# Optimization experiments

Measured on AMD Instinct MI355X. Metric: run time of the kernel, lower is better.

## Reference

```python
import math
import jax, jax.numpy as jnp
from jax import lax

D_MODEL = 2048
BATCH = 4
SEQ = 2048
DEPTH = 4

N_EVEN = (DEPTH + 1) // 2
N_ODD = DEPTH // 2
RMS_EPS = 1e-6
ROPE_THETA = 500000.0
NEG_INF = -1e30
MLA_HEADS = 8
MLA_NOPE = 128
MLA_ROPE = 64
MLA_V = 128
Q_LORA = 512
KV_LORA = 256
MLA_QBLOCK = 128
HY_D = 1024
HY_ORDER = 2
HY_SHORT = 3
HY_EMB = 33
HY_FFN = 64
HY_DECAY_PCT_SHORT = 0.3
HY_DECAY_PCT_LONG = 1.5
HY_TARGET = 1e-2
GQA_HEADS = 16
GQA_KV_HEADS = 4
GQA_HEAD_DIM = 128
GQA_ROT = GQA_HEAD_DIM // 4
WINDOW = 128
BAND_BLOCK = 128
D_FF = 4 * D_MODEL
E_IN = Q_LORA + KV_LORA + MLA_ROPE + 3 * HY_D
MIX_EVEN = MLA_HEADS * MLA_V + HY_D
QKV_ODD = (GQA_HEADS + 2 * GQA_KV_HEADS) * GQA_HEAD_DIM


def rms_norm(x, g):
    x32 = x.astype(jnp.float32)
    y = x32 * lax.rsqrt(jnp.mean(x32 * x32, axis=-1, keepdims=True) + RMS_EPS)
    return (y * g.astype(jnp.float32)).astype(x.dtype)


def rotary(x, pos):
    d = x.shape[-1]
    inv = ROPE_THETA ** (-jnp.arange(0, d, 2, dtype=jnp.float32) / d)
    ang = pos[:, None] * inv[None, :]
    cos = jnp.cos(ang)[None, :, None, :]
    sin = jnp.sin(ang)[None, :, None, :]
    x1, x2 = jnp.split(x.astype(jnp.float32), 2, axis=-1)
    return jnp.concatenate([x1 * cos - x2 * sin, x2 * cos + x1 * sin], axis=-1).astype(x.dtype)


def ada_modulation(c, w, b):
    m = jax.nn.silu(c) @ w + b
    shift, scale, gate = jnp.split(m[:, None, :], 3, axis=-1)
    return shift, scale, gate


def mla_attention(q_lat, kv_lat, k_rope, q_norm_g, kv_norm_g, w_uq, w_ukv, pos):
    B, S, _ = q_lat.shape
    q = (rms_norm(q_lat, q_norm_g) @ w_uq).reshape(B, S, MLA_HEADS, MLA_NOPE + MLA_ROPE)
    q_nope, q_rope = q[..., :MLA_NOPE], rotary(q[..., MLA_NOPE:], pos)
    kv = (rms_norm(kv_lat, kv_norm_g) @ w_ukv).reshape(B, S, MLA_HEADS, MLA_NOPE + MLA_V)
    k_nope, v = kv[..., :MLA_NOPE], kv[..., MLA_NOPE:]
    k_rope = rotary(k_rope[:, :, None, :], pos)[:, :, 0, :]
    scale = (MLA_NOPE + MLA_ROPE) ** -0.5
    nb = S // MLA_QBLOCK
    qn_b = q_nope.reshape(B, nb, MLA_QBLOCK, MLA_HEADS, MLA_NOPE).transpose(1, 0, 2, 3, 4)
    qr_b = q_rope.reshape(B, nb, MLA_QBLOCK, MLA_HEADS, MLA_ROPE).transpose(1, 0, 2, 3, 4)

    def block(args):
        qn, qr = args
        s = jnp.einsum('bqhd,bkhd->bhqk', qn, k_nope) + jnp.einsum('bqhr,bkr->bhqk', qr, k_rope)
        p = jax.nn.softmax(s.astype(jnp.float32) * scale, axis=-1).astype(v.dtype)
        return jnp.einsum('bhqk,bkhd->bqhd', p, v)

    o = lax.map(block, (qn_b, qr_b))
    return o.transpose(1, 0, 2, 3, 4).reshape(B, S, MLA_HEADS * MLA_V)


def short_conv(u, w, b):
    S = u.shape[1]
    pad = HY_SHORT // 2
    up = jnp.pad(u, ((0, 0), (pad, pad), (0, 0)))
    y = b
    for j in range(HY_SHORT):
        y = y + up[:, j:j + S] * w[j]
    return y


def hyena_filters(L, w1, b1, w2, b2, w3, b3, freq, w4):
    f32 = jnp.float32
    t = jnp.linspace(0.0, 1.0, L, dtype=f32)[:, None]
    bands = (HY_EMB - 1) // 2
    wpos = 2.0 * math.pi * jnp.arange(L, dtype=f32) / L
    fb = jnp.linspace(1e-4, bands - 1, bands, dtype=f32)
    fw = wpos[:, None] * fb[None, :]
    z = jnp.concatenate([t, jnp.cos(fw), -jnp.sin(fw)], axis=-1)
    fr = freq.astype(f32)
    h = jnp.sin(fr * (z @ w1.astype(f32) + b1.astype(f32)))
    h = jnp.sin(fr * (h @ w2.astype(f32) + b2.astype(f32)))
    h = jnp.sin(fr * (h @ w3.astype(f32) + b3.astype(f32)))
    h = (h @ w4.astype(f32)).reshape(L, HY_ORDER, 2, HY_D)
    max_decay = math.log(HY_TARGET) / HY_DECAY_PCT_SHORT
    min_decay = math.log(HY_TARGET) / HY_DECAY_PCT_LONG
    deltas = jnp.linspace(min_decay, max_decay, HY_D, dtype=f32)
    decay = jnp.exp(-t * jnp.abs(deltas)[None, :])
    h = h * decay[:, None, None, :]
    fwd, bwd = h[:, :, 0], h[:, :, 1]
    k = jnp.concatenate([fwd, jnp.zeros((1, HY_ORDER, HY_D), f32), bwd[:0:-1]], axis=0)
    return k / jnp.sum(jnp.abs(k), axis=0, keepdims=True)


def fft_long_conv(u, k_hat, skip):
    L = u.shape[1]
    u32 = u.astype(jnp.float32)
    u_hat = jnp.fft.rfft(u32, n=2 * L, axis=1)
    y = jnp.fft.irfft(u_hat * k_hat[None], n=2 * L, axis=1)[:, :L]
    return (y + u32 * skip.astype(jnp.float32)).astype(u.dtype)


def hyena_mixer(hy_in, conv_w, conv_b, f_w1, f_b1, f_w2, f_b2, f_w3, f_b3, f_freq, f_w4, hy_skip):
    S = hy_in.shape[1]
    u = short_conv(hy_in, conv_w, conv_b)
    v, x1, x2 = jnp.split(u, 3, axis=-1)
    k = hyena_filters(S, f_w1, f_b1, f_w2, f_b2, f_w3, f_b3, f_freq, f_w4)
    k_hat = jnp.fft.rfft(k, axis=0)
    z = x1 * fft_long_conv(v, k_hat[:, 0], hy_skip[0])
    return x2 * fft_long_conv(z, k_hat[:, 1], hy_skip[1])


def window_gqa(h, w_qkv, sinks, w_o, pos):
    B, S, _ = h.shape
    G = GQA_HEADS // GQA_KV_HEADS
    BB = BAND_BLOCK
    qkv = h @ w_qkv
    q, k, v = jnp.split(qkv, [GQA_HEADS * GQA_HEAD_DIM, (GQA_HEADS + GQA_KV_HEADS) * GQA_HEAD_DIM], axis=-1)
    q = q.reshape(B, S, GQA_HEADS, GQA_HEAD_DIM)
    k = k.reshape(B, S, GQA_KV_HEADS, GQA_HEAD_DIM)
    v = v.reshape(B, S, GQA_KV_HEADS, GQA_HEAD_DIM)
    q = jnp.concatenate([rotary(q[..., :GQA_ROT], pos), q[..., GQA_ROT:]], axis=-1)
    k = jnp.concatenate([rotary(k[..., :GQA_ROT], pos), k[..., GQA_ROT:]], axis=-1)
    nb = S // BB
    q = q.reshape(B, nb, BB, GQA_KV_HEADS, G, GQA_HEAD_DIM)

    def band(t):
        tp = jnp.pad(t, ((0, 0), (BB, BB), (0, 0), (0, 0))).reshape(B, nb + 2, BB, GQA_KV_HEADS, GQA_HEAD_DIM)
        return jnp.concatenate([tp[:, :-2], tp[:, 1:-1], tp[:, 2:]], axis=2)

    kb, vb = band(k), band(v)
    s = jnp.einsum('bnqhgd,bnkhd->bnhgqk', q, kb).astype(jnp.float32) * (GQA_HEAD_DIM ** -0.5)
    qpos = jnp.arange(nb)[:, None] * BB + jnp.arange(BB)[None, :]
    kpos = (jnp.arange(nb)[:, None] - 1) * BB + jnp.arange(3 * BB)[None, :]
    rel = kpos[:, None, :] - qpos[:, :, None]
    valid = (jnp.abs(rel) <= WINDOW) & (kpos[:, None, :] >= 0) & (kpos[:, None, :] < S)
    s = jnp.where(valid[None, :, None, None], s, NEG_INF)
    sink = jnp.broadcast_to(sinks.astype(jnp.float32).reshape(GQA_KV_HEADS, G)[None, None, :, :, None, None],
                            s.shape[:-1] + (1,))
    p = jax.nn.softmax(jnp.concatenate([s, sink], axis=-1), axis=-1)[..., :-1].astype(vb.dtype)
    o = jnp.einsum('bnhgqk,bnkhd->bnqhgd', p, vb).reshape(B, S, GQA_HEADS * GQA_HEAD_DIM)
    return o @ w_o


def setup_inputs(seed: int = 0) -> dict:
    key = jax.random.key(seed)
    ks = iter(jax.random.split(key, 40))
    f32 = jnp.float32

    def nrm(shape, scale):
        return jax.random.normal(next(ks), shape, f32) * scale

    def gain(shape):
        return 1.0 + nrm(shape, 0.01)

    D = D_MODEL
    return {
        "x": nrm((BATCH, SEQ, D), 1.0),
        "c": nrm((BATCH, D), 1.0),
        "ada_mix_w": nrm((DEPTH, D, 3 * D), 0.5 * D ** -0.5),
        "ada_mix_b": nrm((DEPTH, 3 * D), 0.01),
        "norm_mix_g": gain((DEPTH, D)),
        "ada_mlp_w": nrm((DEPTH, D, 3 * D), 0.5 * D ** -0.5),
        "ada_mlp_b": nrm((DEPTH, 3 * D), 0.01),
        "norm_mlp_g": gain((DEPTH, D)),
        "w_mlp_in": nrm((DEPTH, D, D_FF), D ** -0.5),
        "w_mlp_out": nrm((DEPTH, D_FF, D), D_FF ** -0.5),
        "e_w_in": nrm((N_EVEN, D, E_IN), D ** -0.5),
        "e_q_norm_g": gain((N_EVEN, Q_LORA)),
        "e_kv_norm_g": gain((N_EVEN, KV_LORA)),
        "e_w_uq": nrm((N_EVEN, Q_LORA, MLA_HEADS * (MLA_NOPE + MLA_ROPE)), Q_LORA ** -0.5),
        "e_w_ukv": nrm((N_EVEN, KV_LORA, MLA_HEADS * (MLA_NOPE + MLA_V)), KV_LORA ** -0.5),
        "e_conv_w": nrm((N_EVEN, HY_SHORT, 3 * HY_D), HY_SHORT ** -0.5),
        "e_conv_b": nrm((N_EVEN, 3 * HY_D), 0.01),
        "e_f_w1": nrm((N_EVEN, HY_EMB, HY_FFN), HY_EMB ** -0.5),
        "e_f_b1": nrm((N_EVEN, HY_FFN), 0.01),
        "e_f_w2": nrm((N_EVEN, HY_FFN, HY_FFN), HY_FFN ** -0.5),
        "e_f_b2": nrm((N_EVEN, HY_FFN), 0.01),
        "e_f_w3": nrm((N_EVEN, HY_FFN, HY_FFN), HY_FFN ** -0.5),
        "e_f_b3": nrm((N_EVEN, HY_FFN), 0.01),
        "e_f_freq": gain((N_EVEN, HY_FFN)),
        "e_f_w4": nrm((N_EVEN, HY_FFN, HY_ORDER * 2 * HY_D), HY_FFN ** -0.5),
        "e_hy_skip": nrm((N_EVEN, HY_ORDER, HY_D), 0.1),
        "e_w_out": nrm((N_EVEN, MIX_EVEN, D), MIX_EVEN ** -0.5),
        "o_w_qkv": nrm((N_ODD, D, QKV_ODD), D ** -0.5),
        "o_sinks": nrm((N_ODD, GQA_HEADS), 1.0),
        "o_w_o": nrm((N_ODD, GQA_HEADS * GQA_HEAD_DIM, D), (GQA_HEADS * GQA_HEAD_DIM) ** -0.5),
        "final_norm_g": gain((D,)),
    }


def reference(x, c, ada_mix_w, ada_mix_b, norm_mix_g, ada_mlp_w, ada_mlp_b, norm_mlp_g, w_mlp_in, w_mlp_out,
              e_w_in, e_q_norm_g, e_kv_norm_g, e_w_uq, e_w_ukv, e_conv_w, e_conv_b,
              e_f_w1, e_f_b1, e_f_w2, e_f_b2, e_f_w3, e_f_b3, e_f_freq, e_f_w4, e_hy_skip, e_w_out,
              o_w_qkv, o_sinks, o_w_o, final_norm_g):
    S = x.shape[1]
    pos = jnp.arange(S, dtype=jnp.float32)
    split_pts = [Q_LORA, Q_LORA + KV_LORA, Q_LORA + KV_LORA + MLA_ROPE]
    for l in range(DEPTH):
        shift, scale, gate = ada_modulation(c, ada_mix_w[l], ada_mix_b[l])
        h = rms_norm(x, norm_mix_g[l]) * (1.0 + scale) + shift
        if l % 2 == 0:
            i = l // 2
            z = h @ e_w_in[i]
            q_lat, kv_lat, k_rope, hy_in = jnp.split(z, split_pts, axis=-1)
            a = mla_attention(q_lat, kv_lat, k_rope, e_q_norm_g[i], e_kv_norm_g[i], e_w_uq[i], e_w_ukv[i], pos)
            b = hyena_mixer(hy_in, e_conv_w[i], e_conv_b[i], e_f_w1[i], e_f_b1[i], e_f_w2[i], e_f_b2[i],
                            e_f_w3[i], e_f_b3[i], e_f_freq[i], e_f_w4[i], e_hy_skip[i])
            mix = jnp.concatenate([a, b], axis=-1) @ e_w_out[i]
        else:
            i = l // 2
            mix = window_gqa(h, o_w_qkv[i], o_sinks[i], o_w_o[i], pos)
        x = x + gate * mix
        shift, scale, gate = ada_modulation(c, ada_mlp_w[l], ada_mlp_b[l])
        h = rms_norm(x, norm_mlp_g[l]) * (1.0 + scale) + shift
        x = x + gate * (jnp.square(jax.nn.relu(h @ w_mlp_in[l])) @ w_mlp_out[l])
    return rms_norm(x, final_norm_g)
```

## Files before the change

kernel.hip:

```cpp
#include <hip/hip_runtime.h>
#include <cstdio>
#include <cstdint>
#include <cmath>
namespace pg8 {
#define PG8_LAS __attribute__((address_space(3)))
typedef unsigned short bf16_t;
typedef short bf16x8 __attribute__((ext_vector_type(8)));
typedef float f32x4 __attribute__((ext_vector_type(4)));
typedef unsigned u32x4 __attribute__((ext_vector_type(4)));
constexpr int BM = 256, BK = 64, HALF = 128, HTB = HALF * BK * 2  , STAGE_BYTES = 8 * HTB, NXCD = 8, WGM = 8;

__host__ __device__ __forceinline__ int lds_byte(int r, int c) { const int st = (r >> 4) * 2 + (c >> 5), rr = r & 15, cc = c & 31, ob = rr * 64 + cc * 2; return st * 1024 + (ob ^ (((ob >> 9) & 1) << 5)); }
__host__ __device__ __forceinline__ void stage_rc(int b, int& R, int& C) { const int st = b / 1024, sb = b % 1024, swz = sb ^ (((sb >> 9) & 1) << 5); R = (st >> 1) * 16 + swz / 64; C = (st & 1) * 32 + (swz % 64) / 2; }
__host__ __device__ __forceinline__ int perm32(int rho) { const int n = rho >> 4, i = rho & 15; return 8 * (i >> 2) + 4 * n + (i & 3); }

struct Unit { int pm, pn; };
struct Gemm { const bf16_t* A; const bf16_t* Bt; int M, N, K, lda; };

struct StaticOrder {
    int nM, nN, nwg, G, c;
    __host__ __device__ void init(int M, int N, int G_, int c_) { nM = M / BM; nN = N / BM; nwg = nM * nN; G = G_; c = c_; }
    __host__ __device__ bool next(int i, Unit& u) const {
        const long L = (long)i * G + c; if (L >= nwg) return false;
        int wgid = (int)L; { const int q = nwg / NXCD, r = nwg % NXCD, xcd = wgid % NXCD, off = wgid / NXCD; wgid = (xcd < r ? xcd * (q + 1) : r * (q + 1) + (xcd - r) * q) + off; }
        const int nig = WGM * nN, gid = wgid / nig, fm = gid * WGM, gsz = (nM - fm) < WGM ? (nM - fm) : WGM;
        u.pm = fm + ((wgid % nig) % gsz); u.pn = (wgid % nig) / gsz; return true;
    }
    __device__ __forceinline__ void a_ready(const Unit&) const {}
    __device__ __forceinline__ void done(const Unit&) const {}
};

typedef unsigned u32x2 __attribute__((ext_vector_type(2)));
__device__ __forceinline__ unsigned cvt_pk_bf16(float lo, float hi) { unsigned r; asm volatile("v_cvt_pk_bf16_f32 %0, %1, %2" : "=v"(r) : "v"(lo), "v"(hi)); return r; }

template <int ACT> struct EpiBf16 {
    static constexpr bool PERM = true, AFTER_DRAIN = false;
    bf16_t* O; int ldc; const float* rowss; const float* bias; int bstride;
    float inv_n;
    float* sq0; float* sq1;
    const float* rope;
    __device__ __forceinline__ void operator()(const f32x4 (&acc)[2][2][4][2], const Unit& u, int wr, int wc, int fr, int fq) const {
        const int row0 = u.pm * BM + wr * 64 + fr; const int col0 = u.pn * BM + wc * 32 + 8 * fq;
        f32x4 bv[2][2];
        if (rowss) { const float* bp = bias + (size_t)(u.pm >> 3) * bstride + col0;
#pragma unroll
            for (int bj = 0; bj < 2; ++bj) { bv[bj][0] = bias ? *(const f32x4*)(bp + bj * HALF) : (f32x4){0.f, 0.f, 0.f, 0.f}; bv[bj][1] = bias ? *(const f32x4*)(bp + bj * HALF + 4) : (f32x4){0.f, 0.f, 0.f, 0.f}; } }
        float* sqp = nullptr; if (sq0) { if (u.pn < 2) sqp = sq0; else if (u.pn == 2) sqp = sq1; }
        float rr[2][4];
#pragma unroll
        for (int ai = 0; ai < 2; ++ai)
#pragma unroll
            for (int m = 0; m < 4; ++m) rr[ai][m] = rowss ? rowss[row0 + ai * HALF + m * 16] : 1.0f;
#pragma unroll
        for (int ai = 0; ai < 2; ++ai)
#pragma unroll
            for (int m = 0; m < 4; ++m) { float t = __builtin_amdgcn_rsqf(rr[ai][m] * inv_n + 1e-6f); asm volatile("" : "+v"(t)); rr[ai][m] = rowss ? t : 1.0f; }
#pragma unroll
        for (int ai = 0; ai < 2; ++ai)
#pragma unroll
            for (int m = 0; m < 4; ++m) { const int row = row0 + ai * HALF + m * 16; bf16_t* rowp = O + (size_t)row * ldc + col0;
                const float r = rr[ai][m]; float ssq = 0.f;
#pragma unroll
                for (int bj = 0; bj < 2; ++bj) { f32x4 v0 = acc[ai][bj][m][0], v1 = acc[ai][bj][m][1];
// ... 321 lines not shown
      pv_rd<2>(la_, ha_, vb_); \
      asm volatile("s_waitcnt lgkmcnt(8)" ::: "memory"); ATT_SBAR(); \
      pv_mm(o, pa1_, lb_, hb_); if (HASN) { _Pragma("unroll") for (int r = 8; r < 16; ++r) mx_ = fmaxf(mx_, n0[r]); } ATT_SBAR(); \
      pv_rd<3>(lb_, hb_, vb_); \
      asm volatile("s_waitcnt lgkmcnt(8)" ::: "memory"); ATT_SBAR(); \
      pv_mm(o, pa2_, la_, ha_); if (HASN) { _Pragma("unroll") for (int r = 0; r < 8; ++r) mx_ = fmaxf(mx_, n1[r]); } ATT_SBAR(); \
      asm volatile("s_waitcnt lgkmcnt(0)" ::: "memory"); ATT_SBAR(); \
      pv_mm(o, pa3_, lb_, hb_); if (HASN) { _Pragma("unroll") for (int r = 8; r < 16; ++r) mx_ = fmaxf(mx_, n1[r]); ATT_XMAX(mx_); pmn = mx_; } ATT_SBAR(); } \
  } while (0)
  f32x16 a0 = f32x16{}, a1 = f32x16{}, n0, n1; float pm, pmn = 0.f;
  asm volatile("s_waitcnt vmcnt(0) lgkmcnt(0)\n\ts_barrier" ::: "memory");
  if (nT > 2) ATT_DMA(t_lo + 2, 2);
#pragma unroll
  for (int c = 0; c < NQ; ++c) ATT_QKC(a0, a1, lds, c);
  ATT_MASK(a0, a1, t_lo * 64);
  { float mx = a0[0];
#pragma unroll
    for (int r = 1; r < 16; ++r) mx = fmaxf(mx, a0[r]);
#pragma unroll
    for (int r = 0; r < 16; ++r) mx = fmaxf(mx, a1[r]);
    ATT_XMAX(mx); pm = mx; }
  int slot = 0;
  for (int jj = 0; jj + 1 < nT; ++jj) {
    ATT_LAS unsigned char* slc = lds + slot * SLOT; const int ns = slot == 2 ? 0 : slot + 1; ATT_LAS unsigned char* sln = lds + ns * SLOT;
    ATT_STEP(1, slc, sln, (t_lo + jj + 1) * 64);
    a0 = n0; a1 = n1; pm = pmn;
    asm volatile("s_waitcnt vmcnt(0) lgkmcnt(0)\n\ts_barrier" ::: "memory");
    if (jj + 3 < nT) ATT_DMA(t_lo + jj + 3, slot);
    slot = ns;
  }
  { ATT_LAS unsigned char* slc = lds + slot * SLOT; ATT_STEP(0, slc, slc, 0); }
#undef ATT_STEP
#undef ATT_XMAX
#undef ATT_PK4
#undef ATT_MASK
#undef ATT_QKC
  float lt = l_reg; if (MODE == 1) lt += __builtin_amdgcn_exp2f(sinkl2 - m_reg * C);
  if (hi == 0) li_l[r32] = lt; asm volatile("s_waitcnt lgkmcnt(0)" ::: "memory");
  bf16_t* Ow = Os + (size_t)(q0 + rowoff) * 2048 + r32;
#pragma unroll
  for (int r = 0; r < 16; ++r) { const int orow = crow(r, hi); const float rl = 1.0f / li_l[orow];
#pragma unroll
    for (int d0 = 0; d0 < 4; ++d0) { const unsigned w = cvtpk(o[d0][r] * rl, 0.f); Ow[(size_t)orow * 2048 + d0 * 32] = (bf16_t)(w & 0xffffu); } }
#undef ATT_DMA
}
}

namespace hy {
#define HY_LAS __attribute__((address_space(3)))
typedef float f32x2 __attribute__((ext_vector_type(2)));
typedef float f32x4 __attribute__((ext_vector_type(4)));
constexpr int OFF_A = 0, OFF_B = 32768, OFF_TW = 65536, NTWC = 2730, OFF_RED = OFF_TW + 22528, LDS_BYTES = OFF_RED + 256;
__device__ __forceinline__ int sw(int i) { return i ^ ((i >> 4) & 31); }
__host__ __device__ constexpr int twb(int lh) { return 2 * ((4096 - (4 << (lh - 1))) / 3); }
__device__ __forceinline__ float fadd_s(float a, float b) { float r; asm("v_add_f32_e32 %0, %1, %2" : "=v"(r) : "v"(a), "v"(b)); return r; }
__device__ __forceinline__ float fsub_s(float a, float b) { float r; asm("v_sub_f32_e32 %0, %1, %2" : "=v"(r) : "v"(a), "v"(b)); return r; }
__device__ __forceinline__ float fmul_s(float a, float b) { float r; asm("v_mul_f32_e32 %0, %1, %2" : "=v"(r) : "v"(a), "v"(b)); return r; }
__device__ __forceinline__ float ffma_s(float a, float b, float c) { float r; asm("v_fma_f32 %0, %1, %2, %3" : "=v"(r) : "v"(a), "v"(b), "v"(c)); return r; }
__device__ __forceinline__ float fnma_s(float a, float b, float c) { float r; asm("v_fma_f32 %0, -%1, %2, %3" : "=v"(r) : "v"(a), "v"(b), "v"(c)); return r; }
__device__ __forceinline__ f32x2 cadd(f32x2 a, f32x2 b) { return (f32x2){fadd_s(a.x, b.x), fadd_s(a.y, b.y)}; }
__device__ __forceinline__ f32x2 csub(f32x2 a, f32x2 b) { return (f32x2){fsub_s(a.x, b.x), fsub_s(a.y, b.y)}; }
__device__ __forceinline__ f32x2 cmul(f32x2 a, f32x2 b) { return (f32x2){fnma_s(a.y, b.y, fmul_s(a.x, b.x)), ffma_s(a.y, b.x, fmul_s(a.x, b.y))}; }
__device__ __forceinline__ f32x2 cmulc(f32x2 a, f32x2 b) { return (f32x2){ffma_s(a.y, b.y, fmul_s(a.x, b.x)), fnma_s(a.x, b.y, fmul_s(a.y, b.x))}; }
#define HY_SYNC() do { asm volatile("s_waitcnt lgkmcnt(0)" ::: "memory"); __builtin_amdgcn_s_barrier(); asm volatile("" ::: "memory"); } while (0)
__device__ __forceinline__ void r4f(f32x2& x0, f32x2& x1, f32x2& x2, f32x2& x3, f32x2 w1, f32x2 w2) {
  const f32x2 a0 = cadd(x0, x2), a2 = cmul(csub(x0, x2), w1), a1 = cadd(x1, x3), t = cmul(csub(x1, x3), w1);
  x0 = cadd(a0, a1); x1 = cmul(csub(a0, a1), w2);
  x2 = (f32x2){fadd_s(a2.x, t.y), fsub_s(a2.y, t.x)};
  x3 = cmul((f32x2){fsub_s(a2.x, t.y), fadd_s(a2.y, t.x)}, w2);
}
__device__ __forceinline__ void r4f_z(f32x2& x0, f32x2& x1, f32x2& x2, f32x2& x3, f32x2 w1, f32x2 w2) {
  const f32x2 a0 = x0, a2 = cmul(x0, w1), a1 = x1, t = cmul(x1, w1);
  x0 = cadd(a0, a1); x1 = cmul(csub(a0, a1), w2);
  x2 = (f32x2){fadd_s(a2.x, t.y), fsub_s(a2.y, t.x)};
  x3 = cmul((f32x2){fsub_s(a2.x, t.y), fadd_s(a2.y, t.x)}, w2);
}
__device__ __forceinline__ void r4i(f32x2& x0, f32x2& x1, f32x2& x2, f32x2& x3, f32x2 w1, f32x2 w2) {
  const f32x2 t1 = cmulc(x1, w2), t3 = cmulc(x3, w2);
  const f32x2 b0 = cadd(x0, t1), b1 = csub(x0, t1), b2 = cmulc(cadd(x2, t3), w1), u = cmulc(csub(x2, t3), w1);
  x0 = cadd(b0, b2); x2 = csub(b0, b2);
  x1 = (f32x2){fsub_s(b1.x, u.y), fadd_s(b1.y, u.x)};
  x3 = (f32x2){fadd_s(b1.x, u.y), fsub_s(b1.y, u.x)};
}
template <int LQ, bool ZPAD> __device__ __forceinline__ void r16_fwd(f32x2 (&x)[16], const HY_LAS f32x2* TW, int pos) {
  constexpr int q = 1 << LQ, lh1 = LQ + 3, lh2 = LQ + 1;
#pragma unroll
  for (int jj = 0; jj < 4; ++jj) { const int p1 = pos + jj * q; const f32x2 w1 = TW[twb(lh1) + p1], w2 = TW[twb(lh1) + 4 * q + p1];
    if (ZPAD) r4f_z(x[jj], x[jj + 4], x[jj + 8], x[jj + 12], w1, w2); else r4f(x[jj], x[jj + 4], x[jj + 8], x[jj + 12], w1, w2); }
  { const f32x2 w1 = TW[twb(lh2) + pos], w2 = TW[twb(lh2) + q + pos];
#pragma unroll
    for (int m = 0; m < 4; ++m) r4f(x[4 * m], x[4 * m + 1], x[4 * m + 2], x[4 * m + 3], w1, w2); }
}
template <int LQ> __device__ __forceinline__ void r16_inv(f32x2 (&x)[16], const HY_LAS f32x2* TW, int pos) {
  constexpr int q = 1 << LQ, lh1 = LQ + 3, lh2 = LQ + 1;
  { const f32x2 w1 = TW[twb(lh2) + pos], w2 = TW[twb(lh2) + q + pos];
#pragma unroll
    for (int m = 0; m < 4; ++m) r4i(x[4 * m], x[4 * m + 1], x[4 * m + 2], x[4 * m + 3], w1, w2); }
#pragma unroll
  for (int jj = 0; jj < 4; ++jj) { const int p1 = pos + jj * q; const f32x2 w1 = TW[twb(lh1) + p1], w2 = TW[twb(lh1) + 4 * q + p1];
    r4i(x[jj], x[jj + 4], x[jj + 8], x[jj + 12], w1, w2); }
}
template <int LQ> __device__ __forceinline__ void grp(int g, int& base, int& pos) { pos = g & ((1 << LQ) - 1); base = ((g >> LQ) << (LQ + 4)) + pos; }
template <int LQ, bool ZPAD> __device__ __forceinline__ void pass_fwd(HY_LAS f32x2* X, const HY_LAS f32x2* TW, int g) {
  int base, pos; grp<LQ>(g, base, pos); f32x2 x[16];
#pragma unroll
  for (int j = 0; j < 16; ++j) x[j] = (ZPAD && j >= 8) ? (f32x2){0.f, 0.f} : X[sw(base + (j << LQ))];
  r16_fwd<LQ, ZPAD>(x, TW, pos);
#pragma unroll
  for (int j = 0; j < 16; ++j) X[sw(base + (j << LQ))] = x[j];
}
template <int LQ, bool HALF> __device__ __forceinline__ void pass_inv(HY_LAS f32x2* X, const HY_LAS f32x2* TW, int g) {
  int base, pos; grp<LQ>(g, base, pos); f32x2 x[16];
#pragma unroll
  for (int j = 0; j < 16; ++j) x[j] = X[sw(base + (j << LQ))];
  r16_inv<LQ>(x, TW, pos);
#pragma unroll
  for (int j = 0; j < (HALF ? 8 : 16); ++j) X[sw(base + (j << LQ))] = x[j];
}
__device__ __forceinline__ float bf2f(unsigned short x) { return __uint_as_float((unsigned)x << 16); }
__device__ __forceinline__ unsigned short f2bf(float f) { unsigned r; asm volatile("v_cvt_pk_bf16_f32 %0, %1, %2" : "=v"(r) : "v"(f), "v"(0.f)); return (unsigned short)(r & 0xffffu); }
__device__ __forceinline__ void load_tw(HY_LAS unsigned char* lds, const f32x2* twg, int tid) {
  HY_LAS f32x2* TW = (HY_LAS f32x2*)(lds + OFF_TW);
#pragma unroll
  for (int j = 0; j < 6; ++j) { const int i = tid + 512 * j; if (i < NTWC) TW[i] = twg[i]; }
}

__device__ __forceinline__ void khat_task(HY_LAS unsigned char* lds, const float* KF, f32x2* KH, int li, int cpair, int tid_in) {
  int tid_ = tid_in; asm volatile("" : "+v"(tid_)); const int tid = tid_;
  const int buf = tid >> 8, g = tid & 255, c = 2 * cpair + buf;
  const float* f0 = KF + ((size_t)li * 4096 + c) * 2048;
  const size_t DS = (size_t)1024 * 2048;
  HY_LAS f32x2* X = (HY_LAS f32x2*)(lds + OFF_A + 32768 * buf); const HY_LAS f32x2* TW = (const HY_LAS f32x2*)(lds + OFF_TW);
  float fv0[8], bv0[8], fv1[8], bv1[8]; float an0 = 0.f, an1 = 0.f;
#pragma unroll
  for (int j = 0; j < 8; ++j) { const int t = g + 256 * j; fv0[j] = f0[t]; bv0[j] = f0[DS + t]; fv1[j] = f0[2 * DS + t]; bv1[j] = f0[3 * DS + t]; }
#pragma unroll
  for (int j = 0; j < 8; ++j) { const int t = g + 256 * j; an0 += fabsf(fv0[j]) + (t >= 1 ? fabsf(bv0[j]) : 0.f); an1 += fabsf(fv1[j]) + (t >= 1 ? fabsf(bv1[j]) : 0.f); }
#define HY_WSUM(an) do { \
  an += __builtin_bit_cast(float, __builtin_amdgcn_update_dpp(0, __builtin_bit_cast(int, an), 0xB1, 0xF, 0xF, true)); \
  an += __builtin_bit_cast(float, __builtin_amdgcn_update_dpp(0, __builtin_bit_cast(int, an), 0x4E, 0xF, 0xF, true)); \
  an += __builtin_bit_cast(float, __builtin_amdgcn_update_dpp(0, __builtin_bit_cast(int, an), 0x141, 0xF, 0xF, true)); \
  an += __builtin_bit_cast(float, __builtin_amdgcn_update_dpp(0, __builtin_bit_cast(int, an), 0x140, 0xF, 0xF, true)); \
  an += __builtin_bit_cast(float, __builtin_amdgcn_ds_swizzle(__builtin_bit_cast(int, an), 0x401F)); \
  { auto rr = __builtin_amdgcn_permlane32_swap(__float_as_uint(an), __float_as_uint(an), false, false); an = __uint_as_float(rr[0]) + __uint_as_float(rr[1]); } } while (0)
  HY_WSUM(an0); HY_WSUM(an1);
#undef HY_WSUM
  HY_LAS float* red = (HY_LAS float*)(lds + OFF_RED);
  if ((tid & 63) == 0) { red[(tid >> 6) * 2] = an0; red[(tid >> 6) * 2 + 1] = an1; }
  HY_SYNC();
  const float tot0 = red[buf * 8] + red[buf * 8 + 2] + red[buf * 8 + 4] + red[buf * 8 + 6], tot1 = red[buf * 8 + 1] + red[buf * 8 + 3] + red[buf * 8 + 5] + red[buf * 8 + 7];
  const float inv0 = 1.0f / (tot0 * 4096.0f), inv1 = 1.0f / (tot1 * 4096.0f);
#pragma unroll
  for (int j = 0; j < 8; ++j) { const int t = g + 256 * j; X[sw(t)] = (f32x2){fv0[j] * inv0, fv1[j] * inv1}; if (t >= 1) X[sw(4096 - t)] = (f32x2){bv0[j] * inv0, bv1[j] * inv1}; }
  if (g == 0) { float z0 = 0.f; asm volatile("" : "+v"(z0)); X[sw(2048)] = (f32x2){z0, z0}; }
  HY_SYNC();
  pass_fwd<8, false>(X, TW, g); HY_SYNC();
  pass_fwd<4, false>(X, TW, g); HY_SYNC();
  pass_fwd<0, false>(X, TW, g); HY_SYNC();
  { f32x4* d0 = (f32x4*)(KH + ((size_t)(li * 2 + 0) * 1024 + c) * 4096 + 16 * g); f32x4* d1 = (f32x4*)(KH + ((size_t)(li * 2 + 1) * 1024 + c) * 4096 + 16 * g);
#pragma unroll
    for (int jp = 0; jp < 8; ++jp) { f32x2 k0[2], k1[2];
#pragma unroll
      for (int e = 0; e < 2; ++e) { const int p = 16 * g + 2 * jp + e; const int fq = (int)(__brev((unsigned)p) >> 20), pp = (int)(__brev((unsigned)((4096 - fq) & 4095)) >> 20);
        const f32x2 z = X[sw(p)], zp = X[sw(pp)];
        k0[e] = (f32x2){0.5f * (z.x + zp.x), 0.5f * (z.y - zp.y)}; k1[e] = (f32x2){0.5f * (z.y + zp.y), 0.5f * (zp.x - z.x)}; }
      d0[jp] = (f32x4){k0[0].x, k0[0].y, k0[1].x, k0[1].y}; d1[jp] = (f32x4){k1[0].x, k1[0].y, k1[1].x, k1[1].y}; } }
  HY_SYNC();
}

__device__ __forceinline__ void hyena_unit(HY_LAS unsigned char* lds, const unsigned short* UT, const f32x2* KH, const float* skip, unsigned short* MIXo, int c0, int tid_in) {
  int tid_ = tid_in; asm volatile("" : "+v"(tid_)); const int tid = tid_;
  const int buf = tid >> 8, g = tid & 255;
  HY_LAS f32x2* X = (HY_LAS f32x2*)(lds + OFF_A + 32768 * buf);
  const HY_LAS f32x2* TW = (const HY_LAS f32x2*)(lds + OFF_TW);
  unsigned W01[16], W23[16];
#pragma unroll
  for (int i = 0; i < 16; ++i) { W01[i] = 0u; W23[i] = 0u; }
  const size_t PART = (size_t)4 * 1024 * 2048, BST = (size_t)1024 * 2048;
  const unsigned short* ub = UT + (size_t)(2 * buf) * BST + g;
  int base0, pos0; grp<0>(g, base0, pos0);
  unsigned vraw[8];
#pragma unroll
  for (int j = 0; j < 8; ++j) vraw[j] = (unsigned)ub[(size_t)c0 * 2048 + 256 * j] | ((unsigned)ub[BST + (size_t)c0 * 2048 + 256 * j] << 16);
#pragma unroll 1
  for (int cc = 0; cc < 4; ++cc) {
    const int c = c0 + cc;
    f32x2 zc[8];
#pragma unroll 1
    for (int o = 0; o < 2; ++o) {
      const float sk = skip[o * 1024 + c];
      f32x2 x[16];
      if (o == 0) {
#pragma unroll
        for (int j = 0; j < 8; ++j) x[j] = (f32x2){__uint_as_float(vraw[j] << 16), __uint_as_float(vraw[j] & 0xffff0000u)};
      } else {
#pragma unroll
        for (int j = 0; j < 8; ++j) x[j] = zc[j];
      }
#pragma unroll
      for (int j = 8; j < 16; ++j) x[j] = (f32x2){0.f, 0.f};
      r16_fwd<8, true>(x, TW, g);
#pragma unroll
      for (int j = 0; j < 16; ++j) X[sw(g + (j << 8))] = x[j];
      HY_SYNC();
      f32x4 kk[8];
      { const f32x4* kp = (const f32x4*)(KH + ((size_t)o * 1024 + c) * 4096 + base0);
#pragma unroll
        for (int j = 0; j < 8; ++j) kk[j] = kp[j]; }
      pass_fwd<4, false>(X, TW, g); HY_SYNC();
      {
#pragma unroll
        for (int j = 0; j < 16; ++j) x[j] = X[sw(base0 + j)];
        r16_fwd<0, false>(x, TW, pos0);
#pragma unroll
        for (int j = 0; j < 8; ++j) { x[2 * j] = cmul(x[2 * j], (f32x2){kk[j][0], kk[j][1]}); x[2 * j + 1] = cmul(x[2 * j + 1], (f32x2){kk[j][2], kk[j][3]}); }
        r16_inv<0>(x, TW, pos0);
#pragma unroll
        for (int j = 0; j < 16; ++j) X[sw(base0 + j)] = x[j]; }
      HY_SYNC();
      unsigned graw[8];
      { const unsigned short* gp = ub + (size_t)(o + 1) * PART + (size_t)c * 2048;
#pragma unroll
        for (int j = 0; j < 8; ++j) graw[j] = (unsigned)gp[256 * j] | ((unsigned)gp[BST + 256 * j] << 16); }
      if (o == 1 && cc < 3) {
#pragma unroll
        for (int j = 0; j < 8; ++j) vraw[j] = (unsigned)ub[(size_t)(c + 1) * 2048 + 256 * j] | ((unsigned)ub[BST + (size_t)(c + 1) * 2048 + 256 * j] << 16);
      }
      pass_inv<4, false>(X, TW, g); HY_SYNC();
#pragma unroll
      for (int j = 0; j < 16; ++j) x[j] = X[sw(g + (j << 8))];
      r16_inv<8>(x, TW, g);
#pragma unroll
      for (int j = 0; j < 8; ++j) {
        const float g0 = __uint_as_float(graw[j] << 16), g1 = __uint_as_float(graw[j] & 0xffff0000u);
        if (o == 0) { zc[j] = (f32x2){g0 * (x[j].x + sk * __uint_as_float(vraw[j] << 16)), g1 * (x[j].y + sk * __uint_as_float(vraw[j] & 0xffff0000u))}; }
        else { const float r0 = g0 * (x[j].x + sk * zc[j].x), r1 = g1 * (x[j].y + sk * zc[j].y);
          const unsigned h0 = f2bf(r0), h1 = f2bf(r1);
          if (cc == 0) { W01[2 * j] = h0; W01[2 * j + 1] = h1; } else if (cc == 1) { W01[2 * j] |= h0 << 16; W01[2 * j + 1] |= h1 << 16; }
          else if (cc == 2) { W23[2 * j] = h0; W23[2 * j + 1] = h1; } else { W23[2 * j] |= h0 << 16; W23[2 * j + 1] |= h1 << 16; } }
      }
      HY_SYNC();
    }
  }
#pragma unroll
  for (int j = 0; j < 8; ++j)
#pragma unroll
    for (int e = 0; e < 2; ++e) { const int s = g + 256 * j, b = 2 * buf + e;
      unsigned long long w = (unsigned long long)W01[2 * j + e] | ((unsigned long long)W23[2 * j + e] << 32);
      *(unsigned long long*)(MIXo + ((size_t)b * 2048 + s) * 2048 + 1024 + c0) = w; }
}
}

constexpr int NWAVES = 8;
#define PG8_SP2 true
#define PG8_ALIGN true
#ifndef MK_MULTI
#define MK_MULTI 0
#endif
constexpr int D = 2048, NB = 4, SEQ = 2048, M = NB * SEQ, DFF = 8192, DEPTH = 4;
constexpr int EIN = 3904, EINP = 4096, QL_W = 512, KVL_W = 256, NQ_MLA = 1536, NKV_MLA = 2048, NQKV = 3072;
constexpr float RMS_EPS = 1e-6f;

constexpr size_t MiB = 1u << 20;
constexpr size_t WS_CTL = 0, CTL_ZERO_BYTES = 4 * MiB;
constexpr size_t CTL_ROWSS_OFF = 64 * 1024;
constexpr size_t CTL_ROWSS2_OFF = 320 * 1024;
constexpr size_t CTL_BIAS7_OFF = 2 * MiB;
constexpr size_t CTL_BIAS1_OFF = 2 * MiB + 512 * 1024;
constexpr size_t CTL_MOD_OFF = 1 * MiB;
constexpr size_t WS_WIN = 4 * MiB;
constexpr size_t WS_WOUT = WS_WIN + 128 * MiB;
constexpr size_t WS_WEIN = WS_WOUT + 128 * MiB;
constexpr size_t WS_WEOUT = WS_WEIN + 32 * MiB;
constexpr size_t WS_WQKV = WS_WEOUT + 16 * MiB;
constexpr size_t WS_WO = WS_WQKV + 24 * MiB;
constexpr size_t WS_WUQ = WS_WO + 16 * MiB;
constexpr size_t WS_WUKV = WS_WUQ + 3 * MiB;
constexpr size_t WS_H = WS_WUKV + 2 * MiB;
constexpr size_t WS_Z = WS_H + 32 * MiB;
constexpr size_t WS_Q = WS_Z + 64 * MiB;
constexpr size_t WS_KV = WS_Q + 24 * MiB;
constexpr size_t WS_KR = WS_KV + 32 * MiB;
constexpr size_t WS_QL = WS_KR + 1 * MiB;
// ... 179 lines not shown
#pragma unroll
    for (int i = 0; i < 16; ++i) v[i] = *(const GAS f32x4*)(d.W + (size_t)(k0 + 4 * i + (lane >> 4)) * d.N + n0 + 4 * (lane & 15));
}
__device__ __forceinline__ void cvt_store(const CvtD& d, LAS float* scr, int lane, const f32x4 (&v)[16]) {
    const int K = d.K, nblk = d.N >> 6, kb = d.item / nblk, nb = d.item - kb * nblk, k0 = kb << 6, n0 = nb << 6;
#pragma unroll
    for (int i = 0; i < 16; ++i) { const int kl = 4 * i + (lane >> 4); f32x4 x = v[i]; if (d.kscale) { const float s = d.kscale[k0 + kl]; x = x * s; }
        LAS float* q = scr + kl * 65 + 4 * (lane & 15); q[0] = x[0]; q[1] = x[1]; q[2] = x[2]; q[3] = x[3]; }
    LDS_WAIT(); asm volatile("" ::: "memory");
    if (d.shiftp) {
        float sh[4], ab[4];
#pragma unroll
        for (int b = 0; b < 4; ++b) { sh[b] = d.shiftp[(size_t)b * 6144 + k0 + lane]; ab[b] = 0.f; }
#pragma unroll
        for (int k = 0; k < 64; ++k) { const float w = scr[k * 65 + lane];
#pragma unroll
            for (int b = 0; b < 4; ++b) ab[b] += __builtin_bit_cast(float, __builtin_amdgcn_readlane(__builtin_bit_cast(int, sh[b]), k)) * w; }
#pragma unroll
        for (int b = 0; b < 4; ++b) __hip_atomic_fetch_add(d.biasp + (size_t)b * d.bstride + n0 + lane, ab[b], __ATOMIC_RELAXED, __HIP_MEMORY_SCOPE_AGENT);
    }
    const int c = lane >> 3;
#pragma unroll
    for (int i = 0; i < 8; ++i) { const int n = (lane & 7) + 8 * i; const LAS float* sp = scr + (8 * c) * 65 + n;
        v4u o; o.x = pk2(sp[0 * 65], sp[1 * 65]); o.y = pk2(sp[2 * 65], sp[3 * 65]); o.z = pk2(sp[4 * 65], sp[5 * 65]); o.w = pk2(sp[6 * 65], sp[7 * 65]);
        *(GAS v4u*)(d.WT + (size_t)(n0 + n) * K + k0 + 8 * c) = o; }
    LDS_WAIT(); asm volatile("" ::: "memory");
}

__device__ __forceinline__ void p0_ada(Frame& F, const Args& a) {
    unsigned char* ws = F.ws;
    const int gw = F.vcu * NWAVES + F.wave, NGW = F.G * NWAVES;
    REP(ADA) {
        LAS float* sc = (LAS float*)(F.lds + F.wave * 8192);
        LAS float* tr = sc + 512;
        float* mod = rep_ == PROBE_ADA ? (float*)(ws + CTL_MOD_OFF) : (float*)(ws + WS_END);
        const float* cin = a.in[1];
        for (int t = gw; t < 8 * 32 * 24; t += NGW) {
            const int aa = t / (32 * 24), r = t - aa * (32 * 24), kc = r / 24, nc = r - kc * 24;
            const int l = aa >> 1, sub = aa & 1;
            const float* Wm = (sub ? a.in[5] : a.in[2]) + (size_t)l * D * 6144;
            const float* bias = (sub ? a.in[6] : a.in[3]) + (size_t)l * 6144;
#pragma unroll
            for (int j = 0; j < 4; ++j) { const int idx = F.lane + 64 * j; const int b = idx & 3, kk = idx >> 2;
                const float x = cin[b * D + kc * 64 + kk]; sc[kk * 4 + b] = x / (1.0f + __expf(-x)); }
            LDS_WAIT(); asm volatile("" ::: "memory");
            f32x4 acc[4];
#pragma unroll
            for (int b = 0; b < 4; ++b) acc[b] = (f32x4){0.f, 0.f, 0.f, 0.f};
            const float* wp = Wm + (size_t)(kc * 64) * 6144 + nc * 256 + 4 * F.lane;
#pragma unroll 1
            for (int k0 = 0; k0 < 64; k0 += 32) {
                f32x4 w[32];
#pragma unroll
                for (int k = 0; k < 32; ++k) w[k] = __builtin_nontemporal_load((const GAS f32x4*)(wp + (size_t)(k0 + k) * 6144));
#pragma unroll
                for (int k = 0; k < 32; ++k) { const f32x4 s = *(const LAS f32x4*)(sc + (k0 + k) * 4);
#pragma unroll
                    for (int b = 0; b < 4; ++b) acc[b] += w[k] * s[b]; } }
            if (kc == 0) { const f32x4 bv = *(const GAS f32x4*)(bias + nc * 256 + 4 * F.lane);
#pragma unroll
                for (int b = 0; b < 4; ++b) acc[b] += bv; }
#pragma unroll
            for (int b = 0; b < 4; ++b) *(LAS f32x4*)(tr + b * 256 + 4 * F.lane) = acc[b];
            LDS_WAIT(); asm volatile("" ::: "memory");
#pragma unroll
            for (int b = 0; b < 4; ++b)
#pragma unroll
                for (int j = 0; j < 4; ++j) { const float v = tr[b * 256 + F.lane + 64 * j];
                    __hip_atomic_fetch_add(mod + ((size_t)aa * 4 + b) * 6144 + nc * 256 + F.lane + 64 * j, v, __ATOMIC_RELAXED, __HIP_MEMORY_SCOPE_AGENT); }
            LDS_WAIT(); asm volatile("" ::: "memory");
        }
    }
}
__device__ __forceinline__ void p0_convert(Frame& F, const Args& a) {
    unsigned char* ws = F.ws;
    const int gw = F.vcu * NWAVES + F.wave, NGW = F.G * NWAVES;
    const float* MODp = (const float*)(ws + CTL_MOD_OFF); float* B7 = (float*)(ws + CTL_BIAS7_OFF); float* B1 = (float*)(ws + CTL_BIAS1_OFF);
    REP(CVT) {
        LAS float* scr = (LAS float*)(F.lds + F.wave * 16640);
        constexpr int I_IN = 32 * 128, I_OUT = 128 * 32, I_EIN = 32 * 61, I_EOUT = 32 * 32, I_QKV = 32 * 48, I_WO = 32 * 32, I_UQ = 8 * 24, I_UKV = 4 * 32;
        constexpr int T0 = 4 * I_IN, T1 = T0 + 4 * I_OUT, T2 = T1 + 2 * I_EIN, T3 = T2 + 2 * I_EOUT, T4 = T3 + 2 * I_QKV, T5 = T4 + 2 * I_WO, T6 = T5 + 2 * I_UQ, T7 = T6 + 2 * I_UKV;
        const bool bias_on = (rep_ == PROBE_CVT);
        auto desc = [&](int it) -> CvtD {
            CvtD d; d.kscale = nullptr; d.shiftp = nullptr; d.biasp = nullptr; d.bstride = 0;
            if (it < T0) { const int l = it / I_IN; d.item = it - l * I_IN; d.W = a.in[8] + (size_t)l * D * DFF; d.K = D; d.N = DFF; d.WT = (bf16*)(ws + WS_WIN) + (size_t)l * DFF * D;
                if (bias_on) { d.shiftp = MODp + (size_t)(2 * l + 1) * 4 * 6144; d.biasp = B7 + (size_t)l * 4 * 8192; d.bstride = 8192; } }
            else if (it < T1) { const int q = it - T0, l = q / I_OUT; d.item = q - l * I_OUT; d.W = a.in[9] + (size_t)l * DFF * D; d.K = DFF; d.N = D; d.WT = (bf16*)(ws + WS_WOUT) + (size_t)l * D * DFF; }
            else if (it < T2) { const int q = it - T1, l = q / I_EIN; d.item = q - l * I_EIN; d.W = a.in[10] + (size_t)l * D * EIN; d.K = D; d.N = EIN; d.WT = (bf16*)(ws + WS_WEIN) + (size_t)l * EINP * D;
                if (bias_on && l > 0) { d.shiftp = MODp + (size_t)(4 * l) * 4 * 6144; d.biasp = B1 + (size_t)(2 * l) * 4 * 4096; d.bstride = 4096; } }
            else if (it < T3) { const int q = it - T2, l = q / I_EOUT; d.item = q - l * I_EOUT; d.W = a.in[26] + (size_t)l * D * D; d.K = D; d.N = D; d.WT = (bf16*)(ws + WS_WEOUT) + (size_t)l * D * D; }
            else if (it < T4) { const int q = it - T3, l = q / I_QKV; d.item = q - l * I_QKV; d.W = a.in[27] + (size_t)l * D * NQKV; d.K = D; d.N = NQKV; d.WT = (bf16*)(ws + WS_WQKV) + (size_t)l * NQKV * D;
                if (bias_on) { d.shiftp = MODp + (size_t)(4 * l + 2) * 4 * 6144; d.biasp = B1 + (size_t)(2 * l + 1) * 4 * 4096; d.bstride = 4096; } }
            else if (it < T5) { const int q = it - T4, l = q / I_WO; d.item = q - l * I_WO; d.W = a.in[29] + (size_t)l * D * D; d.K = D; d.N = D; d.WT = (bf16*)(ws + WS_WO) + (size_t)l * D * D; }
            else if (it < T6) { const int q = it - T5, l = q / I_UQ; d.item = q - l * I_UQ; d.W = a.in[13] + (size_t)l * QL_W * NQ_MLA; d.K = QL_W; d.N = NQ_MLA; d.WT = (bf16*)(ws + WS_WUQ) + (size_t)l * NQ_MLA * QL_W; d.kscale = a.in[11] + l * QL_W; }
            else { const int q = it - T6, l = q / I_UKV; d.item = q - l * I_UKV; d.W = a.in[14] + (size_t)l * KVL_W * NKV_MLA; d.K = KVL_W; d.N = NKV_MLA; d.WT = (bf16*)(ws + WS_WUKV) + (size_t)l * NKV_MLA * KVL_W; d.kscale = a.in[12] + l * KVL_W; }
            return d; };
        int it = gw;
        if (it < T7) {
            CvtD d = desc(it); f32x4 v[16]; cvt_load(d, F.lane, v);
            for (;;) {
                const int itn = it + NGW; const bool hn = itn < T7; CvtD dn = d; f32x4 vn[16];
                if (hn) { dn = desc(itn); cvt_load(dn, F.lane, vn); }
                cvt_store(d, scr, F.lane, v);
                if (!hn) break;
                d = dn; it = itn;
#pragma unroll
                for (int i = 0; i < 16; ++i) v[i] = vn[i];
// ... 400 lines not shown
```

Measured before the change: 3.647 ms.

## Precompute swizzled LDS FFT addresses, shrink GEMM group width, drop nontemporal loads

The Hyena FFT passes now compute one swizzled base per thread and XOR a compile-time per-element constant, instead of running the full swizzle function on every LDS access. This is meant to cut integer address arithmetic in the FFT loops. Separately, the GEMM tile-group width WGM drops from 8 to 4, which changes L2 reuse across workgroups. The adaLN modulation weight loads switch from nontemporal to normal loads. The swizzle rewrite must match the old mapping exactly, or the FFT results will be wrong.

Result: no change. 3.633 ms (-0.4%).

```diff
diff --git a/kernel.hip b/kernel.hip
--- a/kernel.hip
+++ b/kernel.hip
@@ -8,7 +8,7 @@
 typedef short bf16x8 __attribute__((ext_vector_type(8)));
 typedef float f32x4 __attribute__((ext_vector_type(4)));
 typedef unsigned u32x4 __attribute__((ext_vector_type(4)));
-constexpr int BM = 256, BK = 64, HALF = 128, HTB = HALF * BK * 2  , STAGE_BYTES = 8 * HTB, NXCD = 8, WGM = 8;
+constexpr int BM = 256, BK = 64, HALF = 128, HTB = HALF * BK * 2  , STAGE_BYTES = 8 * HTB, NXCD = 8, WGM = 4;
 
 __host__ __device__ __forceinline__ int lds_byte(int r, int c) { const int st = (r >> 4) * 2 + (c >> 5), rr = r & 15, cc = c & 31, ob = rr * 64 + cc * 2; return st * 1024 + (ob ^ (((ob >> 9) & 1) << 5)); }
 __host__ __device__ __forceinline__ void stage_rc(int b, int& R, int& C) { const int st = b / 1024, sb = b % 1024, swz = sb ^ (((sb >> 9) & 1) << 5); R = (st >> 1) * 16 + swz / 64; C = (st & 1) * 32 + (swz % 64) / 2; }
@@ -436,6 +436,12 @@
 typedef float f32x4 __attribute__((ext_vector_type(4)));
 constexpr int OFF_A = 0, OFF_B = 32768, OFF_TW = 65536, NTWC = 2730, OFF_RED = OFF_TW + 22528, LDS_BYTES = OFF_RED + 256;
 __device__ __forceinline__ int sw(int i) { return i ^ ((i >> 4) & 31); }
+template <int LQ> __device__ __forceinline__ int swb(int g) {
+  if (LQ == 8) return g ^ (g >> 4);
+  if (LQ == 4) return (((g >> 4) << 8) + (g & 15)) ^ (((g >> 4) & 1) << 4);
+  return (g << 4) ^ (g & 31);
+}
+template <int LQ> __host__ __device__ constexpr int swc(int j) { return LQ == 8 ? 256 * j + 16 * (j & 1) : (LQ == 4 ? 17 * j : j); }
 __host__ __device__ constexpr int twb(int lh) { return 2 * ((4096 - (4 << (lh - 1))) / 3); }
 __device__ __forceinline__ float fadd_s(float a, float b) { float r; asm("v_add_f32_e32 %0, %1, %2" : "=v"(r) : "v"(a), "v"(b)); return r; }
 __device__ __forceinline__ float fsub_s(float a, float b) { float r; asm("v_sub_f32_e32 %0, %1, %2" : "=v"(r) : "v"(a), "v"(b)); return r; }
@@ -486,20 +492,20 @@
 }
 template <int LQ> __device__ __forceinline__ void grp(int g, int& base, int& pos) { pos = g & ((1 << LQ) - 1); base = ((g >> LQ) << (LQ + 4)) + pos; }
 template <int LQ, bool ZPAD> __device__ __forceinline__ void pass_fwd(HY_LAS f32x2* X, const HY_LAS f32x2* TW, int g) {
-  int base, pos; grp<LQ>(g, base, pos); f32x2 x[16];
-#pragma unroll
-  for (int j = 0; j < 16; ++j) x[j] = (ZPAD && j >= 8) ? (f32x2){0.f, 0.f} : X[sw(base + (j << LQ))];
+  int base, pos; grp<LQ>(g, base, pos); f32x2 x[16]; const int sb = swb<LQ>(g);
+#pragma unroll
+  for (int j = 0; j < 16; ++j) x[j] = (ZPAD && j >= 8) ? (f32x2){0.f, 0.f} : X[sb ^ swc<LQ>(j)];
   r16_fwd<LQ, ZPAD>(x, TW, pos);
 #pragma unroll
-  for (int j = 0; j < 16; ++j) X[sw(base + (j << LQ))] = x[j];
+  for (int j = 0; j < 16; ++j) X[sb ^ swc<LQ>(j)] = x[j];
 }
 template <int LQ, bool HALF> __device__ __forceinline__ void pass_inv(HY_LAS f32x2* X, const HY_LAS f32x2* TW, int g) {
-  int base, pos; grp<LQ>(g, base, pos); f32x2 x[16];
-#pragma unroll
-  for (int j = 0; j < 16; ++j) x[j] = X[sw(base + (j << LQ))];
+  int base, pos; grp<LQ>(g, base, pos); f32x2 x[16]; const int sb = swb<LQ>(g);
+#pragma unroll
+  for (int j = 0; j < 16; ++j) x[j] = X[sb ^ swc<LQ>(j)];
   r16_inv<LQ>(x, TW, pos);
 #pragma unroll
-  for (int j = 0; j < (HALF ? 8 : 16); ++j) X[sw(base + (j << LQ))] = x[j];
+  for (int j = 0; j < (HALF ? 8 : 16); ++j) X[sb ^ swc<LQ>(j)] = x[j];
 }
 __device__ __forceinline__ float bf2f(unsigned short x) { return __uint_as_float((unsigned)x << 16); }
 __device__ __forceinline__ unsigned short f2bf(float f) { unsigned r; asm volatile("v_cvt_pk_bf16_f32 %0, %1, %2" : "=v"(r) : "v"(f), "v"(0.f)); return (unsigned short)(r & 0xffffu); }
@@ -562,7 +568,7 @@
   for (int i = 0; i < 16; ++i) { W01[i] = 0u; W23[i] = 0u; }
   const size_t PART = (size_t)4 * 1024 * 2048, BST = (size_t)1024 * 2048;
   const unsigned short* ub = UT + (size_t)(2 * buf) * BST + g;
-  int base0, pos0; grp<0>(g, base0, pos0);
+  int base0, pos0; grp<0>(g, base0, pos0); const int sb8 = swb<8>(g), sb0 = swb<0>(g);
   unsigned vraw[8];
 #pragma unroll
   for (int j = 0; j < 8; ++j) vraw[j] = (unsigned)ub[(size_t)c0 * 2048 + 256 * j] | ((unsigned)ub[BST + (size_t)c0 * 2048 + 256 * j] << 16);
@@ -585,7 +591,7 @@
       for (int j = 8; j < 16; ++j) x[j] = (f32x2){0.f, 0.f};
       r16_fwd<8, true>(x, TW, g);
 #pragma unroll
-      for (int j = 0; j < 16; ++j) X[sw(g + (j << 8))] = x[j];
+      for (int j = 0; j < 16; ++j) X[sb8 ^ swc<8>(j)] = x[j];
       HY_SYNC();
       f32x4 kk[8];
       { const f32x4* kp = (const f32x4*)(KH + ((size_t)o * 1024 + c) * 4096 + base0);
@@ -594,13 +600,13 @@
       pass_fwd<4, false>(X, TW, g); HY_SYNC();
       {
 #pragma unroll
-        for (int j = 0; j < 16; ++j) x[j] = X[sw(base0 + j)];
+        for (int j = 0; j < 16; ++j) x[j] = X[sb0 ^ swc<0>(j)];
         r16_fwd<0, false>(x, TW, pos0);
 #pragma unroll
         for (int j = 0; j < 8; ++j) { x[2 * j] = cmul(x[2 * j], (f32x2){kk[j][0], kk[j][1]}); x[2 * j + 1] = cmul(x[2 * j + 1], (f32x2){kk[j][2], kk[j][3]}); }
         r16_inv<0>(x, TW, pos0);
 #pragma unroll
-        for (int j = 0; j < 16; ++j) X[sw(base0 + j)] = x[j]; }
+        for (int j = 0; j < 16; ++j) X[sb0 ^ swc<0>(j)] = x[j]; }
       HY_SYNC();
       unsigned graw[8];
       { const unsigned short* gp = ub + (size_t)(o + 1) * PART + (size_t)c * 2048;
@@ -612,7 +618,7 @@
       }
       pass_inv<4, false>(X, TW, g); HY_SYNC();
 #pragma unroll
-      for (int j = 0; j < 16; ++j) x[j] = X[sw(g + (j << 8))];
+      for (int j = 0; j < 16; ++j) x[j] = X[sb8 ^ swc<8>(j)];
       r16_inv<8>(x, TW, g);
 #pragma unroll
       for (int j = 0; j < 8; ++j) {
@@ -898,7 +904,7 @@
             for (int k0 = 0; k0 < 64; k0 += 32) {
                 f32x4 w[32];
 #pragma unroll
-                for (int k = 0; k < 32; ++k) w[k] = __builtin_nontemporal_load((const GAS f32x4*)(wp + (size_t)(k0 + k) * 6144));
+                for (int k = 0; k < 32; ++k) w[k] = *(const GAS f32x4*)(wp + (size_t)(k0 + k) * 6144);
 #pragma unroll
                 for (int k = 0; k < 32; ++k) { const f32x4 s = *(const LAS f32x4*)(sc + (k0 + k) * 4);
 #pragma unroll
```
